# Performance work log

Measured on AMD Instinct MI355X. Metric: run time of the kernel, lower is better.

Reference implementation:

```python
import math
import jax, jax.numpy as jnp
from jax import lax

D_MODEL = 1024
BATCH = 32
SEQ = 2048
DEPTH = 2
DEC_BATCH = 16
DEC_SEQ = 64
PAST_LEN = 2048

CHUNK = 64
N_META = 16
RMS_EPS = 1e-6
SSD_HEADS = 16
SSD_HEAD_DIM = 64
SSD_GROUPS = 2
SSD_HPG = SSD_HEADS // SSD_GROUPS
SSD_STATE = 64
SSD_WIDTH = SSD_HEADS * SSD_HEAD_DIM
CONV_W = 4
CONV_DIM = SSD_WIDTH + 2 * SSD_GROUPS * SSD_STATE
S5_WIDTH = D_MODEL // 2
S5_GROUP_CH = 16
S5_GROUPS = S5_WIDTH // S5_GROUP_CH
S5_STATE = 64
SB_HEADS = 8
SB_HEAD_DIM = 64
SB_WIDTH = SB_HEADS * SB_HEAD_DIM
SB_BLOCK = 128
SB_SCALE = 1.0 / math.sqrt(SB_HEAD_DIM)
N_BRANCH = 3
D_FF = 4 * D_MODEL
OFF_Z = 0
OFF_XBC = OFF_Z + SSD_WIDTH
OFF_DT = OFF_XBC + CONV_DIM
OFF_U = OFF_DT + SSD_HEADS
OFF_Q = OFF_U + S5_WIDTH
OFF_K = OFF_Q + SB_WIDTH
OFF_V = OFF_K + SB_WIDTH
OFF_GATE = OFF_V + SB_WIDTH
IN_COLS = OFF_GATE + N_BRANCH * D_MODEL


def rmsnorm(x, g):
    xf = x.astype(jnp.float32)
    return (xf * lax.rsqrt(jnp.mean(xf * xf, axis=-1, keepdims=True) + RMS_EPS)).astype(x.dtype) * g


def causal_dwconv(x, hist, w, b):
    xp = jnp.concatenate([hist.astype(x.dtype), x], axis=1)
    T = x.shape[1]
    y = b
    for k in range(CONV_W):
        y = y + xp[:, k:k + T] * w[k]
    return y, xp[:, -(CONV_W - 1):]


def ssd_scan(x, dt, a, bm, cm, s0):
    bsz, T = x.shape[:2]
    nc = T // CHUNK
    blk = lambda t: t.reshape((bsz, nc, CHUNK) + t.shape[2:])
    x, dt, bm, cm = blk(x), blk(dt), blk(bm), blk(cm)
    a_cum = jnp.cumsum(dt * a, axis=2)
    seg = a_cum[:, :, :, None] - a_cum[:, :, None]
    causal = jnp.tril(jnp.ones((CHUNK, CHUNK), bool))[:, :, None, None]
    decay = jnp.exp(jnp.where(causal, seg, -jnp.inf))
    cb = jnp.einsum('bcign,bcjgn->bcijg', cm, bm)
    y_diag = jnp.einsum('bcijgh,bcjghp->bcighp', cb[..., None] * decay * dt[:, :, None], x)
    to_end = jnp.exp(a_cum[:, :, -1:] - a_cum) * dt
    blk_states = jnp.einsum('bcjgn,bcjgh,bcjghp->bcghpn', bm, to_end, x)
    blk_decay = jnp.exp(a_cum[:, :, -1])

    def step(s, inp):
        dec, st = inp
        return dec[..., None, None] * s + st, s

    s_final, s_in = lax.scan(step, s0.astype(jnp.float32),
                             (jnp.moveaxis(blk_decay, 1, 0), jnp.moveaxis(blk_states, 1, 0)))
    s_in = jnp.moveaxis(s_in, 0, 1)
    y_off = jnp.einsum('bcign,bcghpn,bcigh->bcighp', cm, s_in, jnp.exp(a_cum))
    return (y_diag + y_off).reshape((bsz, T) + x.shape[3:]), s_final


def ssd_branch(h, w_z, w_xbc, w_dt, conv_hist, s0, conv_w, conv_b, dt_bias, a_log, d_skip, norm_w, front):
    bsz, T, _ = h.shape
    z = h @ w_z
    xbc, conv_new = causal_dwconv(h @ w_xbc, conv_hist, conv_w, conv_b)
    xbc = jax.nn.silu(xbc)
    n_bc = SSD_GROUPS * SSD_STATE
    xs = xbc[..., :SSD_WIDTH].reshape(bsz, T, SSD_GROUPS, SSD_HPG, SSD_HEAD_DIM)
    bm = xbc[..., SSD_WIDTH:SSD_WIDTH + n_bc].reshape(bsz, T, SSD_GROUPS, SSD_STATE)
    cm = xbc[..., SSD_WIDTH + n_bc:].reshape(bsz, T, SSD_GROUPS, SSD_STATE)
    dt = jax.nn.softplus((h @ w_dt + dt_bias).astype(jnp.float32)).reshape(bsz, T, SSD_GROUPS, SSD_HPG)
    a = -jnp.exp(a_log.astype(jnp.float32)).reshape(SSD_GROUPS, SSD_HPG)
    back = (-(front + T)) % CHUNK
    pad = lambda t: jnp.pad(t, [(0, 0), (front, back)] + [(0, 0)] * (t.ndim - 2))
    y, s_new = ssd_scan(pad(xs), pad(dt), a, pad(bm), pad(cm), s0)
    y = y[:, front:front + T] + d_skip.reshape(SSD_GROUPS, SSD_HPG)[:, :, None] * xs
    y = y.reshape(bsz, T, SSD_WIDTH) * jax.nn.silu(z)
    gw = SSD_WIDTH // SSD_GROUPS
    y = rmsnorm(y.reshape(bsz, T, SSD_GROUPS, gw), norm_w.reshape(SSD_GROUPS, gw)).reshape(bsz, T, SSD_WIDTH)
    return y.astype(h.dtype), conv_new, s_new


def _complex_affine_combine(e1, e2):
    ar1, ai1, br1, bi1 = e1
    ar2, ai2, br2, bi2 = e2
    return (ar1 * ar2 - ai1 * ai2, ar1 * ai2 + ai1 * ar2,
            ar2 * br1 - ai2 * bi1 + br2, ar2 * bi1 + ai2 * br1 + bi2)


def s5_branch(u, s_re0, s_im0, lam_re, lam_im, log_step, b_re, b_im, c_re, c_im, d_skip):
    f32 = jnp.float32
    bsz, T, _ = u.shape
    ug = u.reshape(bsz, T, S5_GROUPS, S5_GROUP_CH).astype(f32)
    lr, li = lam_re.astype(f32), lam_im.astype(f32)
    step = jnp.exp(log_step.astype(f32))[:, None]
    mag = jnp.exp(lr * step)
    ab_re, ab_im = mag * jnp.cos(li * step), mag * jnp.sin(li * step)
    den = lr * lr + li * li
    nr = ab_re - 1.0
    f_re = (nr * lr + ab_im * li) / den
    f_im = (ab_im * lr - nr * li) / den
    br, bi = b_re.astype(f32), b_im.astype(f32)
    bb_re = f_re[..., None] * br - f_im[..., None] * bi
    bb_im = f_re[..., None] * bi + f_im[..., None] * br
    bu_re = jnp.einsum('btgh,gph->btgp', ug, bb_re)
    bu_im = jnp.einsum('btgh,gph->btgp', ug, bb_im)
    sr, si = s_re0.astype(f32), s_im0.astype(f32)
    bu_re = bu_re.at[:, 0].add(ab_re * sr - ab_im * si)
    bu_im = bu_im.at[:, 0].add(ab_re * si + ab_im * sr)
    a_re = jnp.broadcast_to(ab_re, (1, T) + ab_re.shape)
    a_im = jnp.broadcast_to(ab_im, (1, T) + ab_im.shape)
    _, _, x_re, x_im = lax.associative_scan(_complex_affine_combine, (a_re, a_im, bu_re, bu_im), axis=1)
    y = (jnp.einsum('btgp,ghp->btgh', x_re, c_re.astype(f32))
         - jnp.einsum('btgp,ghp->btgh', x_im, c_im.astype(f32)) + d_skip * ug)
    return y.reshape(bsz, T, S5_WIDTH).astype(u.dtype), x_re[:, -1], x_im[:, -1]


def stick_breaking(q, k, v):
    tq, tk = q.shape[1], k.shape[1]
    n_hist = tk - tq
    outs = []
    for start in range(0, tq, SB_BLOCK):
        end = min(start + SB_BLOCK, tq)
        kend = n_hist + end
        z = jnp.einsum('bqhd,bkhd->bhqk', q[:, start:end], k[:, :kend]).astype(jnp.float32) * SB_SCALE
        q_pos = n_hist + jnp.arange(start, end)
        k_pos = jnp.arange(kend)
        mask = k_pos[None, :] < q_pos[:, None]
        log_keep = jnp.where(mask, jax.nn.log_sigmoid(-z), 0.0)
        later = lax.cumsum(log_keep, axis=3, reverse=True) - log_keep
        w = jnp.where(mask, jnp.exp(jax.nn.log_sigmoid(z) + later), 0.0)
        outs.append(jnp.einsum('bhqk,bkhd->bqhd', w.astype(v.dtype), v[:, :kend]))
    return jnp.concatenate(outs, axis=1)


def trunk_layer(x, k_hist, v_hist, conv_hist, ssd_s0, s5_re0, s5_im0, front, lp):
    bsz, T, _ = x.shape
    w_in = lp['w_in']
    col = lambda off, n: w_in[:, off:off + n]
    h = rmsnorm(x, lp['norm_mix'])
    y_a, conv_new, ssd_new = ssd_branch(h, col(OFF_Z, SSD_WIDTH), col(OFF_XBC, CONV_DIM), col(OFF_DT, SSD_HEADS),
                                        conv_hist, ssd_s0, lp['conv_w'], lp['conv_b'], lp['dt_bias'],
                                        lp['a_log'], lp['d_ssd'], lp['norm_ssd'], front)
    y_b, s5_re, s5_im = s5_branch(h @ col(OFF_U, S5_WIDTH), s5_re0, s5_im0, lp['lam_re'], lp['lam_im'],
                                  lp['log_step'], lp['b_re'], lp['b_im'], lp['c_re'], lp['c_im'], lp['d_s5'])
    glu = jax.nn.gelu(y_b) @ lp['w_glu']
    out_b = glu[..., :D_MODEL] * jax.nn.sigmoid(glu[..., D_MODEL:])
    heads = lambda t: t.reshape(bsz, T, SB_HEADS, SB_HEAD_DIM)
    q = rmsnorm(heads(h @ col(OFF_Q, SB_WIDTH)), lp['q_norm'])
    k = rmsnorm(heads(h @ col(OFF_K, SB_WIDTH)), lp['k_norm'])
    v = heads(h @ col(OFF_V, SB_WIDTH))
    o_c = stick_breaking(q, jnp.concatenate([k_hist.astype(k.dtype), k], axis=1),
                         jnp.concatenate([v_hist.astype(v.dtype), v], axis=1))
    gates = jax.nn.sigmoid(h @ col(OFF_GATE, N_BRANCH * D_MODEL)).reshape(bsz, T, N_BRANCH, D_MODEL)
    mix = (gates[:, :, 0] * (y_a @ lp['w_lift_a']) + gates[:, :, 1] * out_b
           + gates[:, :, 2] * (o_c.reshape(bsz, T, SB_WIDTH) @ lp['w_lift_c']))
    x = x + mix @ lp['w_out']
    h2 = rmsnorm(x, lp['norm_ffn'])
    x = x + jnp.square(jax.nn.relu(h2 @ lp['w_up'])) @ lp['w_down']
    return x, k, v, conv_new, ssd_new, s5_re, s5_im


def setup_inputs(seed: int = 0) -> dict:
    key = jax.random.key(seed)
    ks = jax.random.split(key, 40)
    f32 = jnp.float32
    L = DEPTH

    def nrm(i, shape, scale):
        return jax.random.normal(ks[i], shape, f32) * scale

    def unif(i, shape, lo, hi):
        return jax.random.uniform(ks[i], shape, f32, lo, hi)

    dt0 = jnp.exp(unif(13, (L, SSD_HEADS), math.log(1e-3), math.log(1e-1)))
    n = jnp.arange(S5_STATE, dtype=f32)
    return {
        'x_prompt': nrm(0, (BATCH, SEQ, D_MODEL), 1.0),
        'x_sample': nrm(1, (DEC_BATCH, DEC_SEQ, D_MODEL), 1.0),
        'cache_k': nrm(2, (L, DEC_BATCH, PAST_LEN, SB_HEADS, SB_HEAD_DIM), 1.0),
        'cache_v': nrm(3, (L, DEC_BATCH, PAST_LEN, SB_HEADS, SB_HEAD_DIM), 1.0),
        'state_conv': nrm(4, (L, DEC_BATCH, CONV_W - 1, CONV_DIM), 1.0),
        'state_ssd': nrm(5, (L, DEC_BATCH, SSD_GROUPS, SSD_HPG, SSD_HEAD_DIM, SSD_STATE), 0.1),
        'state_s5_re': nrm(6, (L, DEC_BATCH, S5_GROUPS, S5_STATE), 0.1),
        'state_s5_im': nrm(7, (L, DEC_BATCH, S5_GROUPS, S5_STATE), 0.1),
        'meta_tokens': nrm(8, (N_META, D_MODEL), 1.0),
        'norm_mix': 1.0 + nrm(9, (L, D_MODEL), 0.02),
        'w_in': nrm(10, (L, D_MODEL, IN_COLS), D_MODEL ** -0.5),
        'conv_w': nrm(11, (L, CONV_W, CONV_DIM), CONV_W ** -0.5),
        'conv_b': nrm(12, (L, CONV_DIM), 0.01),
        'dt_bias': dt0 + jnp.log(-jnp.expm1(-dt0)),
        'a_log': jnp.log(unif(14, (L, SSD_HEADS), 1.0, 16.0)),
        'd_ssd': 1.0 + nrm(15, (L, SSD_HEADS), 0.02),
        'norm_ssd': 1.0 + nrm(16, (L, SSD_WIDTH), 0.02),
# ... rest of the reference not shown
```

## Files before the change

kernel.hip:

```cpp
#include <hip/hip_runtime.h>
#include <hip/hip_cooperative_groups.h>
#include <cstdio>
#include <cstdint>
namespace cg = cooperative_groups;

#ifndef MULTI_LAUNCH
#define MULTI_LAUNCH 0
#endif

typedef unsigned short bf16_t;
typedef short bf16x8 __attribute__((ext_vector_type(8)));
typedef float f32x4 __attribute__((ext_vector_type(4)));
typedef unsigned u32x4 __attribute__((ext_vector_type(4)));
typedef unsigned u32x2 __attribute__((ext_vector_type(2)));
#define LAS __attribute__((address_space(3)))

constexpr int D = 1024, NROWS = 67072, NS0 = 65536, NM0 = 66560;
constexpr int TP = 2064, TS = 64, NB_P = 32, NB_S = 16, PAST = 2048;
constexpr int IN_COLS = 7440, N1 = 7680;
constexpr int SSQ_SLOTS = NM0 + 32 * 32;
constexpr float EPS = 1e-6f;
constexpr size_t O_YP = 0, O_YS = 67108864ull, O_KP = O_YS + 1048576ull, SZ_KP = 2ull * 32 * 2064 * 512, O_VP = O_KP + SZ_KP,
                 O_CONVP = O_VP + SZ_KP, O_SSDP = O_CONVP + 2ull * 32 * 3 * 1280, O_S5RP = O_SSDP + 2ull * 32 * 16 * 4096, O_S5IP = O_S5RP + 2ull * 32 * 2048,
                 O_KS = O_S5IP + 2ull * 32 * 2048, O_VS = O_KS + 2ull * 16 * 64 * 512, O_CONVS = O_VS + 2ull * 16 * 64 * 512, O_SSDS = O_CONVS + 2ull * 16 * 3 * 1280,
                 O_S5RS = O_SSDS + 2ull * 16 * 16 * 4096, O_S5IS = O_S5RS + 2ull * 16 * 2048, O_END = O_S5IS + 2ull * 16 * 2048;
constexpr size_t W_BT1 = 0, W_GLU = W_BT1 + (size_t)N1 * 1024 * 2, W_LA = W_GLU + 2048ull * 512 * 2, W_LC = W_LA + 1024ull * 1024 * 2, W_OUT = W_LC + 1024ull * 512 * 2,
                 W_UP = W_OUT + 1024ull * 1024 * 2, W_DOWN = W_UP + 4096ull * 1024 * 2, W_END = W_DOWN + 4096ull * 1024 * 2;
constexpr size_t WS_CTR = W_END, WS_XMETA = WS_CTR + 4096, WS_HB = WS_XMETA + 512ull * 1024 * 4, WS_Z = WS_HB + (size_t)NROWS * 1024 * 2, WS_XBC = WS_Z + (size_t)NROWS * 1024 * 2,
                 WS_U = WS_XBC + (size_t)NROWS * 1280 * 2, WS_Q = WS_U + (size_t)NROWS * 512 * 2, WS_G = WS_Q + (size_t)NROWS * 512 * 2, WS_DT = WS_G + (size_t)NROWS * 3072 * 2,
                 WS_SSQ = WS_DT + (size_t)NROWS * 16 * 4, WS_END = WS_SSQ + (size_t)SSQ_SLOTS * 16 * 4;
constexpr size_t WS_ACT = WS_Z;
static_assert(WS_ACT + (size_t)NROWS * 4096 * 2 <= WS_DT, "ACT overlay");
constexpr int LDS_BYTES = 147456;

struct Params {
    const float* in[34];
    float* out;
    unsigned char* ws;
    int ph_lo, ph_hi;
};
typedef const __attribute__((address_space(4))) Params* CPar;
__device__ __forceinline__ CPar params_ptr() { CPar q = (CPar)__builtin_amdgcn_kernarg_segment_ptr(); asm volatile("" : "+s"(q)); return q; }
#define PIN(i) (p->in[i])
enum { I_XP = 0, I_XS, I_CK, I_CV, I_SCONV, I_SSSD, I_S5R, I_S5I, I_META, I_NMIX, I_WIN, I_CONVW, I_CONVB, I_DTB, I_ALOG, I_DSSD, I_NSSD, I_LRE, I_LIM, I_LSTEP, I_BRE, I_BIM,
       I_CRE, I_CIM, I_DS5, I_WGLU, I_QN, I_KN, I_WLA, I_WLC, I_WOUT, I_NFFN, I_WUP, I_WDOWN };

__device__ __forceinline__ int ltid() { int t = threadIdx.x; asm volatile("" : "+v"(t)); return t; }
__device__ __forceinline__ int lbid() { int t = blockIdx.x; asm volatile("" : "+s"(t)); return t; }
__device__ __forceinline__ int lgdim() { int t = gridDim.x; asm volatile("" : "+s"(t)); return t; }

__device__ __forceinline__ float bf2f(bf16_t v) { return __uint_as_float((unsigned)v << 16); }
__device__ __forceinline__ unsigned pk2(float lo, float hi) { unsigned r; asm volatile("v_cvt_pk_bf16_f32 %0, %1, %2" : "=v"(r) : "v"(lo), "v"(hi)); return r; }
__device__ __forceinline__ float lo_f(unsigned w) { return __uint_as_float(w << 16); }
__device__ __forceinline__ float hi_f(unsigned w) { return __uint_as_float(w & 0xffff0000u); }
__device__ __forceinline__ u32x2 ld_l2_u32x2(const void* ptr) { const unsigned long long v = __hip_atomic_load((const unsigned long long*)ptr, __ATOMIC_RELAXED, __HIP_MEMORY_SCOPE_AGENT); u32x2 r; r[0] = (unsigned)v; r[1] = (unsigned)(v >> 32); return r; }
__device__ __forceinline__ float sigmoidf_(float v) { return __builtin_amdgcn_rcpf(1.f + __expf(-v)); }
__device__ __forceinline__ float siluf_(float v) { return v * sigmoidf_(v); }
__device__ __forceinline__ float geluf_(float y) { const float a = 0.7978845608f * (y + 0.044715f * y * y * y); const float t = __expf(2.f * a); return 0.5f * y * (2.f - 2.f * __builtin_amdgcn_rcpf(t + 1.f)); }
__device__ __forceinline__ float wave_sum(float v) {
#pragma unroll
    for (int o = 1; o < 64; o <<= 1) v += __shfl_xor(v, o);
    return v;
}
__device__ __forceinline__ void sincos_red(double x, float& sn, float& cs) {
    const double k = __builtin_rint(x * 0.63661977236758134308);
    const float r = (float)__builtin_fma(-k, 1.57079632679489661923, x), r2 = r * r;
    const float sp = r + r * r2 * (-1.6666667163e-01f + r2 * (8.3333337680e-03f + r2 * (-1.9841270114e-04f + r2 * 2.7557314297e-06f)));
    const float cp = 1.f + r2 * (-0.5f + r2 * (4.1666667908e-02f + r2 * (-1.3888889225e-03f + r2 * (2.4801587642e-05f - r2 * 2.7557314297e-07f))));
    const int q = ((int)k) & 3;
    sn = (q == 0) ? sp : (q == 1) ? cp : (q == 2) ? -sp : -cp;
    cs = (q == 0) ? cp : (q == 1) ? -sp : (q == 2) ? -cp : sp;
}
__device__ __forceinline__ int row_of(int s, int t) { return s < 32 ? (t < 16 ? NM0 + s * 16 + t : s * 2048 + t - 16) : NS0 + (s - 32) * 64 + t; }
__device__ __forceinline__ int ssq_slot(int r) { return r < NM0 ? r : NM0 + ((r - NM0) >> 4) * 32 + ((r - NM0) & 15); }
__device__ __forceinline__ float* xloc(CPar p, int r) { return r < NM0 ? p->out + (size_t)r * 1024 : (float*)(p->ws + WS_XMETA) + (size_t)(r - NM0) * 1024; }
__device__ __forceinline__ size_t k_off(int l, int r) {
    if (r < NS0) return O_KP + ((size_t)(l * 32 + (r >> 11)) * 2064 + 16 + (r & 2047)) * 512;
    if (r < NM0) { const int rs = r - NS0; return O_KS + ((size_t)(l * 16 + (rs >> 6)) * 64 + (rs & 63)) * 512; }
    const int rm = r - NM0; return O_KP + ((size_t)(l * 32 + (rm >> 4)) * 2064 + (rm & 15)) * 512;
}

namespace pg8 {
constexpr int BM = 256, BK = 64, HALF = 128, HTB = HALF * BK * 2, STAGE_BYTES = 8 * HTB, NXCD = 8, WGM = 8;
__host__ __device__ __forceinline__ int lds_byte(int r, int c) { const int st = (r >> 4) * 2 + (c >> 5), rr = r & 15, cc = c & 31, ob = rr * 64 + cc * 2; return st * 1024 + (ob ^ (((ob >> 9) & 1) << 5)); }
__host__ __device__ __forceinline__ void stage_rc(int b, int& R, int& C) { const int st = b / 1024, sb = b % 1024, swz = sb ^ (((sb >> 9) & 1) << 5); R = (st >> 1) * 16 + swz / 64; C = (st & 1) * 32 + (swz % 64) / 2; }
struct Unit { int pm, pn; };
struct Gemm { const bf16_t* A; const bf16_t* Bt; int M, N, K, lda, ldb; };
struct StaticOrder {
    int nM, nN, nwg, G, c;
    __device__ void init(int M, int N, int G_, int c_) { nM = M / BM; nN = N / BM; nwg = nM * nN; G = G_; c = c_; }
    __device__ bool next(int i, Unit& u) const {
        const long L = (long)i * G + c; if (L >= nwg) return false;
        int wgid = (int)L; { const int q = nwg / NXCD, r = nwg % NXCD, xcd = wgid % NXCD, off = wgid / NXCD; wgid = (xcd < r ? xcd * (q + 1) : r * (q + 1) + (xcd - r) * q) + off; }
        const int nig = WGM * nN, gid = wgid / nig, fm = gid * WGM, gsz = (nM - fm) < WGM ? (nM - fm) : WGM;
        u.pm = fm + ((wgid % nig) % gsz); u.pn = (wgid % nig) / gsz; return true;
    }
};
template <class Epi>
__device__ __forceinline__ void gemm_phase(LAS unsigned char* lds, const Gemm g, const StaticOrder& S, const Epi& E) {
    const int tid = ltid(), wid = __builtin_amdgcn_readfirstlane(tid >> 6), lane = tid & 63, wr = wid >> 2, wc = wid & 3, fr = lane & 15, fq = lane >> 4;
    const int K = g.K, nt = K / BK;
    unsigned voffA[2], voffB[2];
#pragma unroll
    for (int i = 0; i < 2; ++i) { int R, C; stage_rc(tid * 16 + i * 8192, R, C); voffA[i] = (unsigned)(R * g.lda + C) * 2u; voffB[i] = (unsigned)(R * g.ldb + C) * 2u; }
    const size_t kstep = (size_t)(BK * 2);
    const size_t hstepA = (size_t)HALF * g.lda * 2, hstepB = (size_t)HALF * g.ldb * 2;
    const size_t tstepA = 2 * hstepA, tstepB = 2 * hstepB;
    const unsigned ldsw = (unsigned)wid * 1024u;
    const int aoff = lds_byte(wr * 64 + fr, fq * 8), boff = lds_byte(wc * 32 + fr, fq * 8);
#define PG8_SA(b, h) (((b) * 2 + (h)) * HTB)
#define PG8_SB(b, h) ((4 + (b) * 2 + (h)) * HTB)
#define PG8_STAGE(bufoff, gbase, voff) do { _Pragma("unroll") for (int _i = 0; _i < 2; ++_i) \
        __builtin_amdgcn_global_load_lds((const unsigned*)((const char*)(gbase) + (voff)[_i]), (LAS unsigned*)(lds + (bufoff) + ldsw + _i * 8192), 16, 0, 0); } while (0)
#define PG8_LDA(dst, b, h) do { _Pragma("unroll") for (int m = 0; m < 4; ++m) _Pragma("unroll") for (int k = 0; k < 2; ++k) dst[m][k] = *(const LAS bf16x8*)(lds + PG8_SA(b, h) + aoff + m * 2048 + k * 1024); } while (0)
#define PG8_LDB(dst, b, h) do { _Pragma("unroll") for (int n = 0; n < 2; ++n) _Pragma("unroll") for (int k = 0; k < 2; ++k) dst[n][k] = *(const LAS bf16x8*)(lds + PG8_SB(b, h) + boff + n * 2048 + k * 1024); } while (0)
// ... 88 lines not shown
#pragma unroll
                for (int m = 0; m < 4; ++m) { bf16_t* rp = base + (size_t)(rowb + ai * 128 + m * 16) * ld + col0 + ctb;
#pragma unroll
                    for (int bj = 0; bj < 2; ++bj)
#pragma unroll
                        for (int n = 0; n < 2; ++n) { f32x4 v = acc[ai][bj][m][n];
                            if (sig) { v[0] = sigmoidf_(v[0]); v[1] = sigmoidf_(v[1]); v[2] = sigmoidf_(v[2]); v[3] = sigmoidf_(v[3]); }
                            u32x2 o; o[0] = pk2(v[0], v[1]); o[1] = pk2(v[2], v[3]); *(u32x2*)(rp + bj * 128 + n * 16) = o; } }
        } else if (pn < 17) {
            const int seg = (pn - 11) >> 1, head = ((pn - 11) & 1) * 4 + wc;
            const float* nw = seg == 0 ? qn : kn;
            f32x4 wv[2][2];
#pragma unroll
            for (int bj = 0; bj < 2; ++bj)
#pragma unroll
                for (int n = 0; n < 2; ++n) wv[bj][n] = (seg < 2) ? *(const f32x4*)(nw + 32 * bj + 16 * n + 4 * fq) : (f32x4){1.f, 1.f, 1.f, 1.f};
#pragma unroll
            for (int ai = 0; ai < 2; ++ai)
#pragma unroll
                for (int m = 0; m < 4; ++m) { const int row = rowb + ai * 128 + m * 16;
                    float rs = 1.f;
                    if (seg < 2) { float ss = 0.f;
#pragma unroll
                        for (int bj = 0; bj < 2; ++bj)
#pragma unroll
                            for (int n = 0; n < 2; ++n) { const f32x4 v = acc[ai][bj][m][n]; ss += v[0] * v[0] + v[1] * v[1] + v[2] * v[2] + v[3] * v[3]; }
                        ss += __shfl_xor(ss, 16); ss += __shfl_xor(ss, 32);
                        rs = rsqrtf(ss * (1.f / 64.f) + EPS); }
                    if (seg == 0) { bf16_t* rp = Q + (size_t)row * 512 + head * 64 + 4 * fq;
#pragma unroll
                        for (int bj = 0; bj < 2; ++bj)
#pragma unroll
                            for (int n = 0; n < 2; ++n) { const f32x4 v = acc[ai][bj][m][n] * rs * wv[bj][n]; u32x2 o; o[0] = pk2(v[0], v[1]); o[1] = pk2(v[2], v[3]); *(u32x2*)(rp + 32 * bj + 16 * n) = o; }
                    } else { float* rp = out + k_off(layer, row) + (seg == 2 ? (row >= NS0 && row < NM0 ? (O_VS - O_KS) : (O_VP - O_KP)) : 0) + head * 64 + 4 * fq;
#pragma unroll
                        for (int bj = 0; bj < 2; ++bj)
#pragma unroll
                            for (int n = 0; n < 2; ++n) { const f32x4 v = acc[ai][bj][m][n] * rs * wv[bj][n]; *(f32x4*)(rp + 32 * bj + 16 * n) = v; } } }
        } else {
            if (wc == 0) {
#pragma unroll
                for (int ai = 0; ai < 2; ++ai)
#pragma unroll
                    for (int m = 0; m < 4; ++m) *(f32x4*)(DT + (size_t)(rowb + ai * 128 + m * 16) * 16 + 4 * fq) = acc[ai][0][m][0];
            }
        }
    }
};
struct EpiGlu {
    bf16_t* OB;
    __device__ __forceinline__ void operator()(const f32x4 (&acc)[2][2][4][2], const Unit& u, int wr, int wc, int fr, int fq) const {
        const int rowb = u.pm * 256 + wr * 64 + fr, colb = u.pn * 128 + wc * 32 + fq * 4;
#pragma unroll
        for (int ai = 0; ai < 2; ++ai)
#pragma unroll
            for (int m = 0; m < 4; ++m) { bf16_t* rp = OB + (size_t)(rowb + ai * 128 + m * 16) * 1024 + colb;
#pragma unroll
                for (int n = 0; n < 2; ++n) { const f32x4 a = acc[ai][0][m][n], g = acc[ai][1][m][n];
                    u32x2 o; o[0] = pk2(a[0] * sigmoidf_(g[0]), a[1] * sigmoidf_(g[1])); o[1] = pk2(a[2] * sigmoidf_(g[2]), a[3] * sigmoidf_(g[3])); *(u32x2*)(rp + n * 16) = o; } }
    }
};
struct EpiMix {
    bf16_t* R; const bf16_t* G; const bf16_t* OB; int accum;
    __device__ __forceinline__ void operator()(const f32x4 (&acc)[2][2][4][2], const Unit& u, int wr, int wc, int fr, int fq) const {
        const int rowb = u.pm * 256 + wr * 64 + fr, colb = u.pn * 256 + wc * 32 + fq * 4;
#pragma unroll
        for (int ai = 0; ai < 2; ++ai)
#pragma unroll
            for (int m = 0; m < 4; ++m) { const int row = rowb + ai * 128 + m * 16;
#pragma unroll
                for (int bj = 0; bj < 2; ++bj)
#pragma unroll
                    for (int n = 0; n < 2; ++n) { const int col = colb + bj * 128 + n * 16; f32x4 v = acc[ai][bj][m][n];
                        const u32x2 gw = *(const u32x2*)(G + (size_t)row * 3072 + col);
                        v = v * (f32x4){lo_f(gw[0]), hi_f(gw[0]), lo_f(gw[1]), hi_f(gw[1])};
                        if (OB) { const u32x2 g1 = *(const u32x2*)(G + (size_t)row * 3072 + 1024 + col), ob = *(const u32x2*)(OB + (size_t)row * 1024 + col);
                            v = v + (f32x4){lo_f(g1[0]), hi_f(g1[0]), lo_f(g1[1]), hi_f(g1[1])} * (f32x4){lo_f(ob[0]), hi_f(ob[0]), lo_f(ob[1]), hi_f(ob[1])}; }
                        bf16_t* rp = R + (size_t)row * 1024 + col;
                        if (accum) { const u32x2 rw = ld_l2_u32x2(rp); v = v + (f32x4){lo_f(rw[0]), hi_f(rw[0]), lo_f(rw[1]), hi_f(rw[1])}; }
                        u32x2 o; o[0] = pk2(v[0], v[1]); o[1] = pk2(v[2], v[3]); *(u32x2*)rp = o; } }
    }
};
struct EpiRes {
    float* out; float* xmeta;
    __device__ __forceinline__ void operator()(const f32x4 (&acc)[2][2][4][2], const Unit& u, int wr, int wc, int fr, int fq) const {
        const int rowb = u.pm * 256 + wr * 64 + fr, colb = u.pn * 256 + wc * 32 + fq * 4;
        float* base = (u.pm * 256 < NM0) ? out : xmeta - (size_t)NM0 * 1024;
#pragma unroll
        for (int ai = 0; ai < 2; ++ai)
#pragma unroll
            for (int m = 0; m < 4; ++m) { float* rp = base + (size_t)(rowb + ai * 128 + m * 16) * 1024 + colb;
#pragma unroll
                for (int bj = 0; bj < 2; ++bj)
#pragma unroll
                    for (int n = 0; n < 2; ++n) { f32x4* q = (f32x4*)(rp + bj * 128 + n * 16); *q = *q + acc[ai][bj][m][n]; } }
    }
};
struct EpiUp {
    bf16_t* ACT;
    __device__ __forceinline__ void operator()(const f32x4 (&acc)[2][2][4][2], const Unit& u, int wr, int wc, int fr, int fq) const {
        const int rowb = u.pm * 256 + wr * 64 + fr, colb = u.pn * 256 + wc * 32 + fq * 4;
#pragma unroll
        for (int ai = 0; ai < 2; ++ai)
#pragma unroll
            for (int m = 0; m < 4; ++m) { bf16_t* rp = ACT + (size_t)(rowb + ai * 128 + m * 16) * 4096 + colb;
#pragma unroll
                for (int bj = 0; bj < 2; ++bj)
#pragma unroll
                    for (int n = 0; n < 2; ++n) { f32x4 v = acc[ai][bj][m][n];
#pragma unroll
                        for (int j = 0; j < 4; ++j) { const float r = fmaxf(v[j], 0.f); v[j] = r * r; }
                        u32x2 o; o[0] = pk2(v[0], v[1]); o[1] = pk2(v[2], v[3]); *(u32x2*)(rp + bj * 128 + n * 16) = o; } }
    }
};

__device__ __forceinline__ int col_in(int n) {
    if (n < 2304) return n;
    if (n < 2816) return n + 16;
    if (n < 4352) { const int w0 = n - 2816, seg = w0 >> 9, w = w0 & 511, tile = w >> 8, ct = w & 255, bj = ct >> 7, wc = (ct >> 5) & 3, ww = ct & 31;
        return 2832 + seg * 512 + (tile * 4 + wc) * 64 + 32 * bj + ww; }
    if (n < 7424) return n + 16;
    if (n < 7440) return 2304 + (n - 7424);
    return -1;
}
template <int MAP>
__device__ __forceinline__ void prep_w(bf16_t* dst, const float* src, int K, int N, int ld, const float* scale, size_t gtid, size_t gsz) {
    const size_t items = (size_t)(K / 8) * N;
    for (size_t it = gtid; it < items; it += gsz) {
        const int n = (int)(it % N), k8 = (int)(it / N);
        const int c = MAP == 1 ? col_in(n) : (MAP == 2 ? (((n >> 7) & 1) * 1024 + (n >> 8) * 128 + (n & 127)) : n);
        float v[8];
#pragma unroll
        for (int kk = 0; kk < 8; ++kk) { const int k = k8 * 8 + kk; float x = (c >= 0) ? src[(size_t)k * ld + c] : 0.f; if (scale) x *= scale[k]; v[kk] = x; }
        u32x4 o; o[0] = pk2(v[0], v[1]); o[1] = pk2(v[2], v[3]); o[2] = pk2(v[4], v[5]); o[3] = pk2(v[6], v[7]);
        *(u32x4*)(dst + (size_t)n * K + k8 * 8) = o;
    }
}
__device__ __forceinline__ void rmsnorm_rows(CPar p, const float* g, int from_inputs) {
    const int lane = ltid() & 63, gw = lbid() * 8 + (ltid() >> 6), ngw = lgdim() * 8;
    bf16_t* HB = (bf16_t*)(p->ws + WS_HB);
    f32x4 gv[4];
#pragma unroll
    for (int j = 0; j < 4; ++j) gv[j] = *(const f32x4*)(g + lane * 4 + 256 * j);
    for (int r = gw; r < NROWS; r += ngw) {
        float* xl = xloc(p, r);
        const float* src = xl;
        if (from_inputs) src = r < NS0 ? p->in[I_XP] + (size_t)r * 1024 : (r < NM0 ? p->in[I_XS] + (size_t)(r - NS0) * 1024 : p->in[I_META] + (size_t)((r - NM0) & 15) * 1024);
        f32x4 v[4]; float s = 0.f;
#pragma unroll
        for (int j = 0; j < 4; ++j) { v[j] = *(const f32x4*)(src + lane * 4 + 256 * j); s += (v[j][0] * v[j][0] + v[j][1] * v[j][1]) + (v[j][2] * v[j][2] + v[j][3] * v[j][3]); }
        const float rstd = rsqrtf(wave_sum(s) * (1.f / 1024.f) + EPS);
#pragma unroll
        for (int j = 0; j < 4; ++j) { if (from_inputs) *(f32x4*)(xl + lane * 4 + 256 * j) = v[j];
            const f32x4 h = v[j] * rstd * gv[j]; u32x2 o; o[0] = pk2(h[0], h[1]); o[1] = pk2(h[2], h[3]); *(u32x2*)(HB + (size_t)r * 1024 + lane * 4 + 256 * j) = o; }
    }
}
__device__ __forceinline__ void ssd_norm_rows(CPar p) {
    const int lane = ltid() & 63, gw = lbid() * 8 + (ltid() >> 6), ngw = lgdim() * 8;
    bf16_t* Z = (bf16_t*)(p->ws + WS_Z);
    for (int r = gw; r < NROWS; r += ngw) {
#pragma unroll
        for (int j = 0; j < 2; ++j) { u32x4* zp = (u32x4*)(Z + (size_t)r * 1024 + j * 512 + lane * 8); const u32x4 w = *zp;
            float f[8] = {lo_f(w[0]), hi_f(w[0]), lo_f(w[1]), hi_f(w[1]), lo_f(w[2]), hi_f(w[2]), lo_f(w[3]), hi_f(w[3])};
            float ss = 0.f;
#pragma unroll
            for (int i = 0; i < 8; ++i) ss += f[i] * f[i];
            const float rs = rsqrtf(wave_sum(ss) * (1.f / 512.f) + EPS);
            u32x4 o; o[0] = pk2(f[0] * rs, f[1] * rs); o[1] = pk2(f[2] * rs, f[3] * rs); o[2] = pk2(f[4] * rs, f[5] * rs); o[3] = pk2(f[6] * rs, f[7] * rs); *zp = o; }
    }
}
__device__ __forceinline__ void phase_prep(CPar p, int l) {
    const size_t gtid = (size_t)lbid() * 512 + ltid(), gsz = (size_t)lgdim() * 512;
    unsigned char* ws = p->ws;
    prep_w<1>((bf16_t*)(ws + W_BT1), p->in[I_WIN] + (size_t)l * 1024 * IN_COLS, 1024, N1, IN_COLS, nullptr, gtid, gsz);
    prep_w<2>((bf16_t*)(ws + W_GLU), p->in[I_WGLU] + (size_t)l * 512 * 2048, 512, 2048, 2048, nullptr, gtid, gsz);
    prep_w<0>((bf16_t*)(ws + W_LA), p->in[I_WLA] + (size_t)l * 1024 * 1024, 1024, 1024, 1024, p->in[I_NSSD] + l * 1024, gtid, gsz);
    prep_w<0>((bf16_t*)(ws + W_LC), p->in[I_WLC] + (size_t)l * 512 * 1024, 512, 1024, 1024, nullptr, gtid, gsz);
    prep_w<0>((bf16_t*)(ws + W_OUT), p->in[I_WOUT] + (size_t)l * 1024 * 1024, 1024, 1024, 1024, nullptr, gtid, gsz);
    prep_w<0>((bf16_t*)(ws + W_UP), p->in[I_WUP] + (size_t)l * 1024 * 4096, 1024, 4096, 4096, nullptr, gtid, gsz);
    prep_w<0>((bf16_t*)(ws + W_DOWN), p->in[I_WDOWN] + (size_t)l * 4096 * 1024, 4096, 1024, 1024, nullptr, gtid, gsz);
    rmsnorm_rows(p, p->in[I_NMIX] + l * 1024, l == 0);
}

__device__ __forceinline__ bf16_t f2bf_(float v) { return (bf16_t)(pk2(v, v) & 0xffffu); }
__device__ __forceinline__ void ssd_item(CPar p, int l, int item, float* sm) {
    const int tid = ltid(), lane = tid & 63, wave = __builtin_amdgcn_readfirstlane(tid >> 6), rb = wave >> 1, chh = wave & 1, fr = lane & 15, fq = lane >> 4;
    const int s = item < 512 ? (item >> 4) : 32 + ((item - 512) >> 4), h = item & 15, g = h >> 3;
    const bool prompt = s < 32; const int b = prompt ? s : s - 32, T = prompt ? TP : TS;
    constexpr int LB = 72;
    bf16_t *Cb = (bf16_t*)sm, *Bb = Cb + 64 * LB, *XT = Bb + 64 * LB, *WB = XT + 64 * LB, *Mb = WB + 64 * LB, *Sb = Mb + 64 * LB;
    float *sRaw = (float*)(Sb + 64 * LB), *sW = sRaw + 67 * 192, *sdtA = sW + 5 * 192, *sacA = sdtA + 33 * 64, *sw = sacA + 33 * 64;
    const bf16_t* XBC = (const bf16_t*)(p->ws + WS_XBC); bf16_t* Z = (bf16_t*)(p->ws + WS_Z);
    const float* DT = (const float*)(p->ws + WS_DT);
    const float* cw = p->in[I_CONVW] + (size_t)l * 4 * 1280; const float* cb = p->in[I_CONVB] + (size_t)l * 1280;
    const float* hist = p->in[I_SCONV] + (size_t)(l * 16 + b) * 3 * 1280;
    const float dtb = p->in[I_DTB][l * 16 + h], aneg = -__expf(p->in[I_ALOG][l * 16 + h]), dsk = p->in[I_DSSD][l * 16 + h];
    float* sout = prompt ? p->out + O_SSDP + ((size_t)(l * 32 + b) * 16 + h) * 4096 : p->out + O_SSDS + ((size_t)(l * 16 + b) * 16 + h) * 4096;
    for (int i = tid; i < 5 * 192; i += 512) { const int k = i / 192, ch = i - k * 192; const int col = ch < 64 ? h * 64 + ch : (ch < 128 ? 1024 + g * 64 + (ch - 64) : 1152 + g * 64 + (ch - 128));
        sW[i] = k < 4 ? cw[k * 1280 + col] : cb[col]; }
    f32x4 accS[2];
#pragma unroll
    for (int c2 = 0; c2 < 2; ++c2)
#pragma unroll
        for (int r = 0; r < 4; ++r) { const int pp = rb * 16 + fq * 4 + r, n = chh * 32 + c2 * 16 + fr;
            const float v = prompt ? 0.f : p->in[I_SSSD][((size_t)(l * 16 + b) * 16 + h) * 4096 + pp * 64 + n]; accS[c2][r] = v; Sb[pp * LB + n] = f2bf_(v); }
    const int nch = (T + 63) >> 6;
    { const int wv = tid >> 6, ln = tid & 63; float xv[5];
#pragma unroll
        for (int r = 0; r < 5; ++r) { const int c = wv + 8 * r, t = c * 64 + ln; xv[r] = (c < nch && t < T) ? DT[(size_t)row_of(s, t) * 16 + h] + dtb : -1e30f; }
#pragma unroll
        for (int r = 0; r < 5; ++r) { const int c = wv + 8 * r;
            if (c < nch) { const float x = xv[r]; const float dtv = x < -1e29f ? 0.f : (x > 20.f ? x : log1pf(__expf(x))); float cs = dtv * aneg;
#pragma unroll
                for (int o = 1; o < 64; o <<= 1) { const float nb = __shfl_up(cs, o); if (ln >= o) cs += nb; }
                sdtA[c * 64 + ln] = dtv; sacA[c * 64 + ln] = cs; } } }
    u32x4 pf[4];
#define SSD_ISSUE(cc) do { _Pragma("unroll") for (int it4 = 0; it4 < 4; ++it4) { const int pi = tid + it4 * 512; pf[it4] = (u32x4){0u, 0u, 0u, 0u}; \
        if (pi < 67 * 24) { const int rl = pi / 24, pc = pi - rl * 24, seg = pc >> 3, q8 = pc & 7, tt = (cc) * 64 - 3 + rl; \
            const int col = (seg == 0 ? h * 64 : (seg == 1 ? 1024 + g * 64 : 1152 + g * 64)) + q8 * 8; \
            if (tt >= 0 && tt < T) pf[it4] = *(const u32x4*)(XBC + (size_t)row_of(s, tt) * 1280 + col); } } } while (0)
#define SSD_FRAG(P, r0, ks) (*(const bf16x8*)((P) + ((r0) + fr) * LB + (ks) * 32 + fq * 8))
    SSD_ISSUE(0);
#pragma unroll 1
    for (int c = 0; c < nch; ++c) {
        const int t0 = c * 64; const float* sdt = sdtA + t0; const float* sac = sacA + t0;
        __syncthreads();
#pragma unroll
        for (int it4 = 0; it4 < 4; ++it4) { const int pi = tid + it4 * 512;
            if (pi < 67 * 24) { const int rl = pi / 24, pc = pi - rl * 24, seg = pc >> 3, q8 = pc & 7, tt = t0 - 3 + rl;
                const u32x4 w = pf[it4];
                f32x4 f0 = {lo_f(w[0]), hi_f(w[0]), lo_f(w[1]), hi_f(w[1])}, f1 = {lo_f(w[2]), hi_f(w[2]), lo_f(w[3]), hi_f(w[3])};
                if (tt < 0 && !prompt) { const int col = (seg == 0 ? h * 64 : (seg == 1 ? 1024 + g * 64 : 1152 + g * 64)) + q8 * 8; const float* hp = hist + (3 + tt) * 1280 + col; f0 = *(const f32x4*)hp; f1 = *(const f32x4*)(hp + 4); }
                float* dp = sRaw + rl * 192 + seg * 64 + q8 * 8; *(f32x4*)dp = f0; *(f32x4*)(dp + 4) = f1; } }
        if (tid < 64) sw[tid] = __expf(sac[63] - sac[tid]) * sdt[tid];
        if (c + 1 < nch) SSD_ISSUE(c + 1);
        bf16_t zq[2][4];
#pragma unroll
        for (int c2 = 0; c2 < 2; ++c2)
#pragma unroll
            for (int r = 0; r < 4; ++r) { const int t = t0 + rb * 16 + fq * 4 + r; zq[c2][r] = (t < T) ? Z[(size_t)row_of(s, t) * 1024 + h * 64 + chh * 32 + c2 * 16 + fr] : (bf16_t)0; }
        __syncthreads();
        if (tid < 384) { const int ch = tid % 192, tlb = (tid / 192) * 32, cc = ch & 63;
            const float w0 = sW[ch], w1 = sW[192 + ch], w2 = sW[384 + ch], w3 = sW[576 + ch], bias = sW[768 + ch];
            float r0 = sRaw[(tlb + 0) * 192 + ch], r1 = sRaw[(tlb + 1) * 192 + ch], r2 = sRaw[(tlb + 2) * 192 + ch];
            float ov[32];
#pragma unroll
            for (int i2 = 0; i2 < 32; ++i2) { const float r3 = sRaw[(tlb + i2 + 3) * 192 + ch];
                const float v = bias + w0 * r0 + w1 * r1 + w2 * r2 + w3 * r3; ov[i2] = (t0 + tlb + i2 < T) ? siluf_(v) : 0.f; r0 = r1; r1 = r2; r2 = r3; }
            if (ch < 128) { bf16_t* dst = (ch < 64 ? XT : WB) + cc * LB + tlb;
#pragma unroll
                for (int q4 = 0; q4 < 4; ++q4) { u32x4 w;
#pragma unroll
                    for (int c4 = 0; c4 < 4; ++c4) { const int i2 = q4 * 8 + c4 * 2; const float s0 = ch < 64 ? 1.f : sw[tlb + i2], s1 = ch < 64 ? 1.f : sw[tlb + i2 + 1]; w[c4] = pk2(ov[i2] * s0, ov[i2 + 1] * s1); }
                    *(u32x4*)(dst + q4 * 8) = w; } }
            if (ch >= 64) { bf16_t* dst = (ch < 128 ? Bb : Cb) + tlb * LB + cc;
#pragma unroll
                for (int i2 = 0; i2 < 32; ++i2) dst[i2 * LB] = f2bf_(ov[i2]); } }
        __syncthreads();
        f32x4 acc2[2];
        { const bf16x8 aC0 = SSD_FRAG(Cb, rb * 16, 0), aC1 = SSD_FRAG(Cb, rb * 16, 1);
#pragma unroll
            for (int c2 = 0; c2 < 2; ++c2) { const int j0 = chh * 32 + c2 * 16;
// ... 187 lines not shown

#define XB_TMO      128
#define XB_XCNT(j)  (256  + 64 * (j))
#define XB_XSUB(j)  (1280 + 64 * (j))
#define XB_XGEN(j)  (2304 + 64 * (j))
#define XB_TOP      3328
#define XB_TOPGEN   3392
#define XCD_BAR_WORDS 3456
#define XB_SPIN_CAP (1u << 18)

__device__ __forceinline__ unsigned xb_ld(unsigned* p)              { return __hip_atomic_load(p, __ATOMIC_RELAXED, __HIP_MEMORY_SCOPE_AGENT); }
__device__ __forceinline__ unsigned xb_add(unsigned* p, unsigned v) { return __hip_atomic_fetch_add(p, v, __ATOMIC_RELAXED, __HIP_MEMORY_SCOPE_AGENT); }
__device__ __forceinline__ unsigned xb_xcc_id() { return (unsigned)__builtin_amdgcn_s_getreg((3 << 11) | 20) & 0xFu; }
#define XB_SPIN(cond, bar) do { unsigned _sp = 0; while (cond) { __builtin_amdgcn_s_sleep(1); \
    if ((++_sp & 255u) == 0u) { if (xb_ld(&(bar)[XB_TMO])) break; if (_sp > XB_SPIN_CAP) { atomicAdd(&(bar)[XB_TMO], 1u); break; } } } } while (0)

struct XcdBarrier {
    unsigned* bar; unsigned x;
    volatile LAS unsigned* st;
};

__device__ __forceinline__ XcdBarrier xcd_barrier_post(unsigned* bar, volatile LAS unsigned* st) {
    XcdBarrier b; b.bar = bar; b.x = xb_xcc_id(); b.st = st;
    if (threadIdx.x == 0) (void)xb_add(&bar[XB_XCNT(b.x)], 1u);
    return b;
}
__device__ __forceinline__ void xcd_barrier_complete(unsigned* bar, unsigned x, unsigned& nloc, unsigned& nx) {
    const unsigned G = gridDim.x * gridDim.y * gridDim.z;
    unsigned sum, cnt, mine, sp = 0u;
    for (;;) {
        sum = 0u; cnt = 0u; mine = 0u;
#pragma unroll
        for (unsigned j = 0; j < 16; ++j) { const unsigned c = xb_ld(&bar[XB_XCNT(j)]); sum += c; cnt += (c > 0u) ? 1u : 0u; mine = (j == x) ? c : mine; }
        if (sum == G) break;
        __builtin_amdgcn_s_sleep(1);
        if ((++sp & 255u) == 0u) { if (xb_ld(&bar[XB_TMO])) break; if (sp > XB_SPIN_CAP) { atomicAdd(&bar[XB_TMO], 1u); break; } }
    }
    nloc = mine > 0u ? mine : 1u; nx = cnt > 0u ? cnt : 1u;
}

__device__ __forceinline__ void xcd_barrier(const XcdBarrier& b) {
    asm volatile("s_waitcnt vmcnt(0)" ::: "memory");
    __syncthreads();
    if (threadIdx.x == 0) {
        unsigned* bar = b.bar;
        __builtin_amdgcn_s_waitcnt(0);
        unsigned nloc = b.st[0], nx = b.st[1];
        if (nloc == 0u) { xcd_barrier_complete(bar, b.x, nloc, nx); b.st[0] = nloc; b.st[1] = nx; }
        const unsigned old = xb_add(&bar[XB_XSUB(b.x)], 1u);
        const unsigned gen = old / nloc;
        if (old + 1u == (gen + 1u) * nloc) {
            __builtin_amdgcn_fence(__ATOMIC_RELEASE, "agent");
            asm volatile("s_waitcnt vmcnt(0)" ::: "memory");
            const unsigned og = xb_add(&bar[XB_TOP], 1u);
            const unsigned tg = og / nx;
            if (og + 1u == (tg + 1u) * nx) xb_add(&bar[XB_TOPGEN], 1u);
            else XB_SPIN(xb_ld(&bar[XB_TOPGEN]) == tg, bar);
            __builtin_amdgcn_fence(__ATOMIC_ACQUIRE, "agent");
            xb_add(&bar[XB_XGEN(b.x)], 1u);
            asm volatile("s_waitcnt vmcnt(0)" ::: "memory");
        } else {
            XB_SPIN(xb_ld(&bar[XB_XGEN(b.x)]) == gen, bar);
            __builtin_amdgcn_fence(__ATOMIC_ACQUIRE, "agent");
            asm volatile("s_waitcnt vmcnt(0)" ::: "memory");
        }
    }
    __syncthreads();
}
__global__ __launch_bounds__(512, 2) void mega(Params pk) {
    extern __shared__ __attribute__((aligned(16))) unsigned char smem[];
    cg::grid_group grid = cg::this_grid();
    LAS unsigned char* lds = (LAS unsigned char*)smem;
    const int ph_lo = pk.ph_lo, ph_hi = pk.ph_hi;
    volatile LAS unsigned* xst = (volatile LAS unsigned*)(lds + (LDS_BYTES - 16));
    if (threadIdx.x == 0) { xst[0] = 0u; xst[1] = 0u; }
    const XcdBarrier xb = xcd_barrier_post((unsigned*)(pk.ws + WS_SSQ), xst);
    for (int ph = ph_lo; ph < ph_hi; ++ph) {
        if (ph == ph_lo + 1) grid.sync();
        else if (ph > ph_lo + 1) xcd_barrier(xb);
        CPar p = params_ptr();
        unsigned char* ws = p->ws;
        bf16_t *HB = (bf16_t*)(ws + WS_HB), *Z = (bf16_t*)(ws + WS_Z), *XBC = (bf16_t*)(ws + WS_XBC), *U = (bf16_t*)(ws + WS_U), *Q = (bf16_t*)(ws + WS_Q), *G = (bf16_t*)(ws + WS_G);
        float *DT = (float*)(ws + WS_DT), *XM = (float*)(ws + WS_XMETA);
        const int l = ph / 9, sub = ph - l * 9;
        pg8::StaticOrder S;
        if (sub == 0) {
#ifndef SKIP0
            phase_prep(p, l);
#endif
        } else if (sub == 1) {
            S.init(NROWS, N1, lgdim(), lbid());
            EpiIn E{Z, XBC, U, Q, G, DT, p->out, p->in[I_QN] + l * 64, p->in[I_KN] + l * 64, l};
#ifndef SKIP1
            pg8::gemm_phase(lds, pg8::Gemm{HB, (const bf16_t*)(ws + W_BT1), NROWS, N1, 1024, 1024, 1024}, S, E);
#endif
        } else if (sub == 2) {
#ifndef SKIP2
            phase_mixers(p, l, (float*)smem);
#endif
        } else if (sub == 3) {
            ssd_norm_rows(p);
            S.init(NROWS, 2048, lgdim(), lbid());
            EpiGlu E{XBC};
            pg8::gemm_phase(lds, pg8::Gemm{U, (const bf16_t*)(ws + W_GLU), NROWS, 2048, 512, 512, 512}, S, E);
        } else if (sub == 4) {
            S.init(NROWS, 1024, lgdim(), lbid());
            for (int call = 0; call < 2; ++call) {
                EpiMix E; pg8::Gemm g;
                if (call == 0) { E = EpiMix{HB, G, XBC, 0}; g = pg8::Gemm{Z, (const bf16_t*)(ws + W_LA), NROWS, 1024, 1024, 1024, 1024}; }
                else { E = EpiMix{HB, G + 2048, nullptr, 1}; g = pg8::Gemm{Q, (const bf16_t*)(ws + W_LC), NROWS, 1024, 512, 512, 512}; }
#ifndef SKIP3
                pg8::gemm_phase(lds, g, S, E);
#endif
            }
        } else if (sub == 5) {
            S.init(NROWS, 1024, lgdim(), lbid());
            EpiRes E{p->out, XM};
#ifndef SKIP4
            pg8::gemm_phase(lds, pg8::Gemm{HB, (const bf16_t*)(ws + W_OUT), NROWS, 1024, 1024, 1024, 1024}, S, E);
#endif
        } else if (sub == 6) {
            rmsnorm_rows(p, p->in[I_NFFN] + l * 1024, 0);
        } else if (sub == 7) {
            S.init(NROWS, 4096, lgdim(), lbid());
            EpiUp E{(bf16_t*)(ws + WS_ACT)};
#ifndef SKIP6
            pg8::gemm_phase(lds, pg8::Gemm{HB, (const bf16_t*)(ws + W_UP), NROWS, 4096, 1024, 1024, 1024}, S, E);
#endif
        } else {
            S.init(NROWS, 1024, lgdim(), lbid());
            EpiRes E{p->out, XM};
#ifndef SKIP7
            pg8::gemm_phase(lds, pg8::Gemm{(const bf16_t*)(ws + WS_ACT), (const bf16_t*)(ws + W_DOWN), NROWS, 1024, 4096, 4096, 4096}, S, E);
#endif
        }
    }
}

extern "C" void kernel_launch(void* const* d_in, const int* in_sizes, int n_in, void* d_out, int out_size, void* d_ws, size_t ws_size, hipStream_t stream) {
    static int grid = 0;
    if (grid == 0) {
        if (n_in != 34 || (size_t)out_size != O_END || ws_size < WS_END) { fprintf(stderr, "kernel_launch: unexpected shapes n_in %d out %d ws %zu (need %zu)\n", n_in, out_size, ws_size, (size_t)WS_END); grid = -1; return; }
        int dev = 0, cus = 0, per_cu = 0;
        hipGetDevice(&dev); hipDeviceGetAttribute(&cus, hipDeviceAttributeMultiprocessorCount, dev);
        if (hipFuncSetAttribute((const void*)mega, hipFuncAttributeMaxDynamicSharedMemorySize, LDS_BYTES) != hipSuccess) { fprintf(stderr, "kernel_launch: hipFuncSetAttribute failed\n"); grid = -1; return; }
        if (hipOccupancyMaxActiveBlocksPerMultiprocessor(&per_cu, (const void*)mega, 512, LDS_BYTES) != hipSuccess || per_cu < 1) { fprintf(stderr, "kernel_launch: occupancy query says %d\n", per_cu); per_cu = 1; }
        (void)hipGetLastError();
        grid = cus * per_cu;
    }
    if (grid < 0) return;
    if (hipMemsetAsync((char*)d_ws + WS_CTR, 0, 4096, stream) != hipSuccess || hipMemsetAsync((char*)d_ws + WS_SSQ, 0, XCD_BAR_WORDS * 4, stream) != hipSuccess) { fprintf(stderr, "kernel_launch: memset failed\n"); return; }
    Params p{};
    for (int i = 0; i < 34; ++i) p.in[i] = (const float*)d_in[i];
    p.out = (float*)d_out; p.ws = (unsigned char*)d_ws;
#if MULTI_LAUNCH
    for (int ph = 0; ph < 18; ++ph) { p.ph_lo = ph; p.ph_hi = ph + 1; hipLaunchKernelGGL(mega, dim3(grid), dim3(512), LDS_BYTES, stream, p); }
#else
    p.ph_lo = 0; p.ph_hi = 18;
    void* args[] = {&p};
    hipError_t e = hipLaunchCooperativeKernel((const void*)mega, dim3(grid), dim3(512), args, LDS_BYTES, stream);
    if (e != hipSuccess) fprintf(stderr, "cooperative launch failed: %s (grid %d)\n", hipGetErrorString(e), grid);
#endif
}
```

Before: 10.31 ms.

## Fuse FFN RMSNorm into out-projection epilogue and up-projection epilogue

The separate FFN pre-RMSNorm phase is removed. The output-projection epilogue now writes a bf16 copy of the residual and atomically accumulates per-row sum of squares. The norm weight is folded into W_up at prep time, and the row rsqrt scale is applied in the up-GEMM epilogue before the squared ReLU. This saves one full pass over the activations and one grid barrier per layer, at the cost of extra atomics and bf16 stores in the residual epilogue.

New measurement: 10.27 ms. About the same (-0.4%).

```diff
diff --git a/kernel.hip b/kernel.hip
--- a/kernel.hip
+++ b/kernel.hip
@@ -29,8 +29,11 @@
 constexpr size_t WS_CTR = W_END, WS_XMETA = WS_CTR + 4096, WS_HB = WS_XMETA + 512ull * 1024 * 4, WS_Z = WS_HB + (size_t)NROWS * 1024 * 2, WS_XBC = WS_Z + (size_t)NROWS * 1024 * 2,
                  WS_U = WS_XBC + (size_t)NROWS * 1280 * 2, WS_Q = WS_U + (size_t)NROWS * 512 * 2, WS_G = WS_Q + (size_t)NROWS * 512 * 2, WS_DT = WS_G + (size_t)NROWS * 3072 * 2,
                  WS_SSQ = WS_DT + (size_t)NROWS * 16 * 4, WS_END = WS_SSQ + (size_t)SSQ_SLOTS * 16 * 4;
+constexpr size_t WS_XB2 = WS_DT - (size_t)NROWS * 1024 * 2;
+constexpr size_t WS_SSQX = WS_SSQ + 16384;
 constexpr size_t WS_ACT = WS_Z;
-static_assert(WS_ACT + (size_t)NROWS * 4096 * 2 <= WS_DT, "ACT overlay");
+static_assert(WS_ACT + (size_t)NROWS * 4096 * 2 <= WS_XB2, "ACT overlay");
+static_assert(WS_SSQX + 2ull * NROWS * 4 <= WS_END, "ssqx");
 constexpr int LDS_BYTES = 147456;
 
 struct Params {
@@ -285,34 +288,36 @@
     }
 };
 struct EpiRes {
-    float* out; float* xmeta;
+    float* out; float* xmeta; bf16_t* XB; float* ssq;
     __device__ __forceinline__ void operator()(const f32x4 (&acc)[2][2][4][2], const Unit& u, int wr, int wc, int fr, int fq) const {
         const int rowb = u.pm * 256 + wr * 64 + fr, colb = u.pn * 256 + wc * 32 + fq * 4;
         float* base = (u.pm * 256 < NM0) ? out : xmeta - (size_t)NM0 * 1024;
 #pragma unroll
         for (int ai = 0; ai < 2; ++ai)
 #pragma unroll
-            for (int m = 0; m < 4; ++m) { float* rp = base + (size_t)(rowb + ai * 128 + m * 16) * 1024 + colb;
+            for (int m = 0; m < 4; ++m) { const int row = rowb + ai * 128 + m * 16; float* rp = base + (size_t)row * 1024 + colb; float ss = 0.f;
 #pragma unroll
                 for (int bj = 0; bj < 2; ++bj)
 #pragma unroll
-                    for (int n = 0; n < 2; ++n) { f32x4* q = (f32x4*)(rp + bj * 128 + n * 16); *q = *q + acc[ai][bj][m][n]; } }
+                    for (int n = 0; n < 2; ++n) { f32x4* q = (f32x4*)(rp + bj * 128 + n * 16); const f32x4 v = *q + acc[ai][bj][m][n]; *q = v;
+                        if (XB) { u32x2 o; o[0] = pk2(v[0], v[1]); o[1] = pk2(v[2], v[3]); *(u32x2*)(XB + (size_t)row * 1024 + colb + bj * 128 + n * 16) = o; ss += (v[0] * v[0] + v[1] * v[1]) + (v[2] * v[2] + v[3] * v[3]); } }
+                if (XB) { ss += __shfl_xor(ss, 16); ss += __shfl_xor(ss, 32); if (fq == 0) __hip_atomic_fetch_add(ssq + row, ss, __ATOMIC_RELAXED, __HIP_MEMORY_SCOPE_AGENT); } }
     }
 };
 struct EpiUp {
-    bf16_t* ACT;
+    bf16_t* ACT; const float* ssq;
     __device__ __forceinline__ void operator()(const f32x4 (&acc)[2][2][4][2], const Unit& u, int wr, int wc, int fr, int fq) const {
         const int rowb = u.pm * 256 + wr * 64 + fr, colb = u.pn * 256 + wc * 32 + fq * 4;
 #pragma unroll
         for (int ai = 0; ai < 2; ++ai)
 #pragma unroll
-            for (int m = 0; m < 4; ++m) { bf16_t* rp = ACT + (size_t)(rowb + ai * 128 + m * 16) * 4096 + colb;
+            for (int m = 0; m < 4; ++m) { bf16_t* rp = ACT + (size_t)(rowb + ai * 128 + m * 16) * 4096 + colb; const float rs = rsqrtf(ssq[rowb + ai * 128 + m * 16] * (1.f / 1024.f) + EPS);
 #pragma unroll
                 for (int bj = 0; bj < 2; ++bj)
 #pragma unroll
                     for (int n = 0; n < 2; ++n) { f32x4 v = acc[ai][bj][m][n];
 #pragma unroll
-                        for (int j = 0; j < 4; ++j) { const float r = fmaxf(v[j], 0.f); v[j] = r * r; }
+                        for (int j = 0; j < 4; ++j) { const float r = fmaxf(v[j] * rs, 0.f); v[j] = r * r; }
                         u32x2 o; o[0] = pk2(v[0], v[1]); o[1] = pk2(v[2], v[3]); *(u32x2*)(rp + bj * 128 + n * 16) = o; } }
     }
 };
@@ -380,7 +385,7 @@
     prep_w<0>((bf16_t*)(ws + W_LA), p->in[I_WLA] + (size_t)l * 1024 * 1024, 1024, 1024, 1024, p->in[I_NSSD] + l * 1024, gtid, gsz);
     prep_w<0>((bf16_t*)(ws + W_LC), p->in[I_WLC] + (size_t)l * 512 * 1024, 512, 1024, 1024, nullptr, gtid, gsz);
     prep_w<0>((bf16_t*)(ws + W_OUT), p->in[I_WOUT] + (size_t)l * 1024 * 1024, 1024, 1024, 1024, nullptr, gtid, gsz);
-    prep_w<0>((bf16_t*)(ws + W_UP), p->in[I_WUP] + (size_t)l * 1024 * 4096, 1024, 4096, 4096, nullptr, gtid, gsz);
+    prep_w<0>((bf16_t*)(ws + W_UP), p->in[I_WUP] + (size_t)l * 1024 * 4096, 1024, 4096, 4096, p->in[I_NFFN] + l * 1024, gtid, gsz);
     prep_w<0>((bf16_t*)(ws + W_DOWN), p->in[I_WDOWN] + (size_t)l * 4096 * 1024, 4096, 1024, 1024, nullptr, gtid, gsz);
     rmsnorm_rows(p, p->in[I_NMIX] + l * 1024, l == 0);
 }
@@ -734,7 +739,7 @@
         unsigned char* ws = p->ws;
         bf16_t *HB = (bf16_t*)(ws + WS_HB), *Z = (bf16_t*)(ws + WS_Z), *XBC = (bf16_t*)(ws + WS_XBC), *U = (bf16_t*)(ws + WS_U), *Q = (bf16_t*)(ws + WS_Q), *G = (bf16_t*)(ws + WS_G);
         float *DT = (float*)(ws + WS_DT), *XM = (float*)(ws + WS_XMETA);
-        const int l = ph / 9, sub = ph - l * 9;
+        const int l = ph >> 3, sub = ph & 7;
         pg8::StaticOrder S;
         if (sub == 0) {
 #ifndef SKIP0
@@ -767,24 +772,16 @@
             }
         } else if (sub == 5) {
             S.init(NROWS, 1024, lgdim(), lbid());
-            EpiRes E{p->out, XM};
-#ifndef SKIP4
+            EpiRes E{p->out, XM, (bf16_t*)(ws + WS_XB2), (float*)(ws + WS_SSQX) + (size_t)l * NROWS};
             pg8::gemm_phase(lds, pg8::Gemm{HB, (const bf16_t*)(ws + W_OUT), NROWS, 1024, 1024, 1024, 1024}, S, E);
-#endif
         } else if (sub == 6) {
-            rmsnorm_rows(p, p->in[I_NFFN] + l * 1024, 0);
-        } else if (sub == 7) {
             S.init(NROWS, 4096, lgdim(), lbid());
-            EpiUp E{(bf16_t*)(ws + WS_ACT)};
-#ifndef SKIP6
-            pg8::gemm_phase(lds, pg8::Gemm{HB, (const bf16_t*)(ws + W_UP), NROWS, 4096, 1024, 1024, 1024}, S, E);
-#endif
+            EpiUp E{(bf16_t*)(ws + WS_ACT), (const float*)(ws + WS_SSQX) + (size_t)l * NROWS};
+            pg8::gemm_phase(lds, pg8::Gemm{(const bf16_t*)(ws + WS_XB2), (const bf16_t*)(ws + W_UP), NROWS, 4096, 1024, 1024, 1024}, S, E);
         } else {
             S.init(NROWS, 1024, lgdim(), lbid());
-            EpiRes E{p->out, XM};
-#ifndef SKIP7
+            EpiRes E{p->out, XM, nullptr, nullptr};
             pg8::gemm_phase(lds, pg8::Gemm{(const bf16_t*)(ws + WS_ACT), (const bf16_t*)(ws + W_DOWN), NROWS, 1024, 4096, 4096, 4096}, S, E);
-#endif
         }
     }
 }
@@ -801,14 +798,14 @@
         grid = cus * per_cu;
     }
     if (grid < 0) return;
-    if (hipMemsetAsync((char*)d_ws + WS_CTR, 0, 4096, stream) != hipSuccess || hipMemsetAsync((char*)d_ws + WS_SSQ, 0, XCD_BAR_WORDS * 4, stream) != hipSuccess) { fprintf(stderr, "kernel_launch: memset failed\n"); return; }
+    if (hipMemsetAsync((char*)d_ws + WS_CTR, 0, 4096, stream) != hipSuccess || hipMemsetAsync((char*)d_ws + WS_SSQ, 0, 16384 + 2ull * NROWS * 4, stream) != hipSuccess) { fprintf(stderr, "kernel_launch: memset failed\n"); return; }
     Params p{};
     for (int i = 0; i < 34; ++i) p.in[i] = (const float*)d_in[i];
     p.out = (float*)d_out; p.ws = (unsigned char*)d_ws;
 #if MULTI_LAUNCH
-    for (int ph = 0; ph < 18; ++ph) { p.ph_lo = ph; p.ph_hi = ph + 1; hipLaunchKernelGGL(mega, dim3(grid), dim3(512), LDS_BYTES, stream, p); }
+    for (int ph = 0; ph < 16; ++ph) { p.ph_lo = ph; p.ph_hi = ph + 1; hipLaunchKernelGGL(mega, dim3(grid), dim3(512), LDS_BYTES, stream, p); }
 #else
-    p.ph_lo = 0; p.ph_hi = 18;
+    p.ph_lo = 0; p.ph_hi = 16;
     void* args[] = {&p};
     hipError_t e = hipLaunchCooperativeKernel((const void*)mega, dim3(grid), dim3(512), args, LDS_BYTES, stream);
     if (e != hipSuccess) fprintf(stderr, "cooperative launch failed: %s (grid %d)\n", hipGetErrorString(e), grid);
```
